# Optimization experiments

Hardware: AMD Instinct MI355X
Metric: run time of the kernel (lower is better)

Reference implementation:

```python
"""Hybrid decoder block with parallel head groups (Hymba-style integration).

One layer:
  h   = RMSNorm(x)
  P   = h @ W_in        single combined projection, columns partitioned among
                        the stick-breaking group (q, k, v) and the GLA group
                        (q, k, v, low-rank gate stage 1, output gate)
  o_A = stick-breaking attention over 8 heads (head dim 64), strictly causal
  o_B = chunked gated linear attention over 4 heads (dk 64, dv 128)
  each group output is RMS-normalised per head (GLA additionally swish-gated),
  concatenated over head groups -> W_out -> residual add
  h   = RMSNorm(x); ConvFFN: up-proj -> causal depthwise conv (width 3)
        -> SiLU-gated product -> down-proj -> residual add
  final RMSNorm.
Inputs: x (BATCH, SEQ, D_MODEL) float32 plus per-layer stacked weights.
Output: (BATCH, SEQ, D_MODEL).
"""
import jax, jax.numpy as jnp
from jax import lax
import numpy as np

D_MODEL = 1024
BATCH = 32
SEQ = 2048
DEPTH = 1

SB_HEAD_DIM = 64
SB_WIDTH = D_MODEL // 2
SB_HEADS = SB_WIDTH // SB_HEAD_DIM
GLA_HEADS = 4
GLA_WIDTH = D_MODEL - SB_WIDTH
GLA_DV = GLA_WIDTH // GLA_HEADS
GLA_DK = GLA_DV // 2
GLA_KEY_WIDTH = GLA_HEADS * GLA_DK
GLA_GATE_RANK = 16
GLA_GATE_NORMALIZER = 16.0
GLA_CHUNK = 64
Q_BLOCK = 128
D_FF = 2816
CONV_WIDTH = 3
EPS = 1e-6

IN_SPLITS = (SB_WIDTH, SB_WIDTH, SB_WIDTH,
             GLA_KEY_WIDTH, GLA_KEY_WIDTH, GLA_WIDTH,
             GLA_GATE_RANK, GLA_WIDTH)
IN_COLS = sum(IN_SPLITS)


def rms_norm(x, g):
    xf = x.astype(jnp.float32)
    y = xf * lax.rsqrt(jnp.mean(xf * xf, axis=-1, keepdims=True) + EPS)
    return (y * g.astype(jnp.float32)).astype(x.dtype)


def head_rms_norm(o, g):
    B, H, S, d = o.shape
    of = o.astype(jnp.float32)
    of = of * lax.rsqrt(jnp.mean(of * of, axis=-1, keepdims=True) + EPS)
    of = jnp.transpose(of, (0, 2, 1, 3)).reshape(B, S, H * d)
    return (of * g.astype(jnp.float32)).astype(o.dtype)


def to_heads(t, n_heads):
    B, S, W = t.shape
    return jnp.transpose(t.reshape(B, S, n_heads, W // n_heads), (0, 2, 1, 3))


def stick_breaking_attention(q, k, v):
    """q, k, v: (B, H, S, d). A[t,s] = beta_ts * prod_{s<j<t}(1 - beta_tj), s < t."""
    B, H, S, d = q.shape
    scale = d ** -0.5
    outs = []
    for i in range(S // Q_BLOCK):
        q0 = i * Q_BLOCK
        kn = q0 + Q_BLOCK
        z = jnp.einsum('bhqd,bhkd->bhqk', q[:, :, q0:kn], k[:, :, :kn]).astype(jnp.float32) * scale
        t_idx = q0 + jnp.arange(Q_BLOCK)[:, None]
        s_idx = jnp.arange(kn)[None, :]
        strict = s_idx < t_idx
        log1m = jnp.where(strict, -jax.nn.softplus(z), 0.0)
        after = lax.cumsum(log1m, axis=3, reverse=True) - log1m
        w = jnp.where(strict, jnp.exp(jax.nn.log_sigmoid(z) + after), 0.0)
        outs.append(jnp.einsum('bhqk,bhkd->bhqd', w.astype(v.dtype), v[:, :, :kn]))
    return jnp.concatenate(outs, axis=2)


def gla_chunked(q, k, v, log_a):
    """q, k, log_a: (B, H, S, dk); v: (B, H, S, dv).
    S_t = diag(a_t) S_{t-1} + k_t^T v_t ; o_t = q_t S_t (inclusive of t)."""
    B, H, S, dk = q.shape
    dv = v.shape[-1]
    C = GLA_CHUNK
    N = S // C
    f32 = jnp.float32
    qf = q.astype(f32).reshape(B, H, N, C, dk) * (dk ** -0.5)
    kf = k.astype(f32).reshape(B, H, N, C, dk)
    vf = v.astype(f32).reshape(B, H, N, C, dv)
    b = jnp.cumsum(log_a.astype(f32).reshape(B, H, N, C, dk), axis=3)
    b_last = b[:, :, :, -1:, :]
    q_dec = qf * jnp.exp(b)
    k_inv = kf * jnp.exp(-b)
    k_end = kf * jnp.exp(b_last - b)
    causal = jnp.tril(jnp.ones((C, C), dtype=f32))
    attn = jnp.einsum('bhnik,bhnjk->bhnij', q_dec, k_inv) * causal
    o_intra = jnp.einsum('bhnij,bhnjv->bhniv', attn, vf)
    chunk_kv = jnp.einsum('bhnck,bhncv->bhnkv', k_end, vf)
    decay = jnp.exp(b_last[:, :, :, 0, :])

    def step(state, inp):
        kv_n, dec_n = inp
        return dec_n[..., None] * state + kv_n, state

    init = jnp.zeros((B, H, dk, dv), dtype=f32)
    _, prev = lax.scan(step, init, (jnp.moveaxis(chunk_kv, 2, 0), jnp.moveaxis(decay, 2, 0)))
    prev = jnp.moveaxis(prev, 0, 2)
    o_inter = jnp.einsum('bhnck,bhnkv->bhncv', q_dec, prev)
    return (o_intra + o_inter).reshape(B, H, S, dv).astype(v.dtype)


def causal_depthwise_conv(u, w, bias):
    S = u.shape[1]
    up = jnp.pad(u, ((0, 0), (CONV_WIDTH - 1, 0), (0, 0)))
    out = bias
    for tap in range(CONV_WIDTH):
        out = out + w[tap] * up[:, tap:tap + S]
    return out


def setup_inputs(seed: int = 0) -> dict:
    key = jax.random.key(seed)
    ks = jax.random.split(key, 16)
    nrm = lambda k, shape, s: jax.random.normal(k, shape, dtype=jnp.float32) * s
    gain = lambda k, shape: 1.0 + 0.02 * jax.random.normal(k, shape, dtype=jnp.float32)
    return {
        "x": nrm(ks[0], (BATCH, SEQ, D_MODEL), 1.0),
        "attn_norm_g": gain(ks[1], (DEPTH, D_MODEL)),
        "w_in": nrm(ks[2], (DEPTH, D_MODEL, IN_COLS), D_MODEL ** -0.5),
        "w_gate_up": nrm(ks[3], (DEPTH, GLA_GATE_RANK, GLA_KEY_WIDTH), GLA_GATE_RANK ** -0.5),
        "b_gate_up": nrm(ks[4], (DEPTH, GLA_KEY_WIDTH), 0.1),
        "sb_out_g": gain(ks[5], (DEPTH, SB_WIDTH)),
        "gla_out_g": gain(ks[6], (DEPTH, GLA_WIDTH)),
        "w_out": nrm(ks[7], (DEPTH, D_MODEL, D_MODEL), D_MODEL ** -0.5),
        "ffn_norm_g": gain(ks[8], (DEPTH, D_MODEL)),
        "w_ffn_up": nrm(ks[9], (DEPTH, D_MODEL, 2 * D_FF), D_MODEL ** -0.5),
        "conv_w": nrm(ks[10], (DEPTH, CONV_WIDTH, 2 * D_FF), CONV_WIDTH ** -0.5),
        "conv_b": nrm(ks[11], (DEPTH, 2 * D_FF), 0.01),
        "w_ffn_down": nrm(ks[12], (DEPTH, D_FF, D_MODEL), D_FF ** -0.5),
        "final_norm_g": gain(ks[13], (D_MODEL,)),
    }


def reference(x, attn_norm_g, w_in, w_gate_up, b_gate_up, sb_out_g, gla_out_g, w_out,
              ffn_norm_g, w_ffn_up, conv_w, conv_b, w_ffn_down, final_norm_g):
    offsets = list(np.cumsum(IN_SPLITS)[:-1])
    for l in range(DEPTH):
        h = rms_norm(x, attn_norm_g[l])
        proj = h @ w_in[l]
        sb_q, sb_k, sb_v, g_q, g_k, g_v, g_lr, g_og = jnp.split(proj, offsets, axis=-1)

        o_sb = stick_breaking_attention(to_heads(sb_q, SB_HEADS), to_heads(sb_k, SB_HEADS),
                                        to_heads(sb_v, SB_HEADS))
        o_sb = head_rms_norm(o_sb, sb_out_g[l])

        log_a = jax.nn.log_sigmoid((g_lr @ w_gate_up[l] + b_gate_up[l]).astype(jnp.float32)) / GLA_GATE_NORMALIZER
        o_gla = gla_chunked(to_heads(g_q, GLA_HEADS), to_heads(g_k, GLA_HEADS),
                            to_heads(g_v, GLA_HEADS), to_heads(log_a, GLA_HEADS))
        o_gla = head_rms_norm(o_gla, gla_out_g[l]) * jax.nn.silu(g_og)

        x = x + jnp.concatenate([o_sb, o_gla], axis=-1) @ w_out[l]

        h = rms_norm(x, ffn_norm_g[l])
        u = causal_depthwise_conv(h @ w_ffn_up[l], conv_w[l], conv_b[l])
        a, val = jnp.split(u, 2, axis=-1)
        x = x + (jax.nn.silu(a) * val) @ w_ffn_down[l]
    return rms_norm(x, final_norm_g)
```

## Files before the change

### kernel.hip

```cpp
#include <hip/hip_runtime.h>
#include <hip/hip_cooperative_groups.h>
#include <cstdio>
#include <cstdint>
namespace cg = cooperative_groups;

#define DI __device__ __forceinline__
#define LAS __attribute__((address_space(3)))
typedef unsigned short bf16_t;
typedef short bf16x8 __attribute__((ext_vector_type(8)));
typedef short s16x4 __attribute__((ext_vector_type(4)));
typedef float f32x4 __attribute__((ext_vector_type(4)));
typedef float f32x2 __attribute__((ext_vector_type(2)));
typedef float f32x16 __attribute__((ext_vector_type(16)));
typedef unsigned u32x4 __attribute__((ext_vector_type(4)));
typedef unsigned u32x2 __attribute__((ext_vector_type(2)));
typedef __bf16 bf16x2_t __attribute__((ext_vector_type(2)));

constexpr int T = 65536, SEQ = 2048, NB = 32, D = 1024;
constexpr int PP = 3072;
constexpr int Q_OFF = 0, K_OFF = 512, V_OFF = 1024, GQ_OFF = 1536, GK_OFF = 1792, GV_OFF = 2048, OG_OFF = 2560;
constexpr int N1 = 3328;
constexpr int DFF = 2816, NU = 5632;
constexpr float EPS = 1e-6f;
constexpr float LOG2E = 1.4426950408889634f;
constexpr float QSCALE = 0.125f * LOG2E;

constexpr size_t MiB = 1u << 20;
constexpr size_t WS_CTL = 0;
constexpr size_t WS_SSQ2 = 256 * 1024, WS_SSQ3 = 512 * 1024, WS_RSTD1 = 768 * 1024;
constexpr size_t WS_QK0 = 1 * MiB;
constexpr size_t WS_WIN = 2 * MiB, WS_WOUT = 9 * MiB, WS_WUP = 11 * MiB, WS_WDN = 22 * MiB;
constexpr size_t WS_HHEAD = 28 * MiB, WS_HTAIL = 39 * MiB;
constexpr size_t WS_XB = 64 * MiB;
constexpr size_t WS_PROJ = 192 * MiB;
constexpr size_t WS_B2 = 576 * MiB;
constexpr size_t WS_OCAT = 640 * MiB;
constexpr size_t WS_G = 192 * MiB;
constexpr size_t WS_END = 768 * MiB;

constexpr int GEMM_LDS = 131072;
constexpr int HALO_OFF = GEMM_LDS;
constexpr int MISC_OFF = HALO_OFF + 10240;
constexpr int LDS_BYTES = 147456;

DI unsigned cvt_pk_bf16(float lo, float hi) { f32x2 v = {lo, hi}; bf16x2_t b = __builtin_convertvector(v, bf16x2_t); return __builtin_bit_cast(unsigned, b); }
DI float bf2f(unsigned short v) { return __uint_as_float(((unsigned)v) << 16); }
DI float bflo(unsigned w) { return __uint_as_float(w << 16); }
// ... 290 lines not shown
                    for (int c = 0; c < 4; ++c) o[c] = a[c] * v[c] * __builtin_amdgcn_rcpf(1.f + fexp2(-a[c] * LOG2E));
                    acc[ai][0][m][n] = o; pa = ca; pv = cv;
                    asm volatile("" : "+v"(acc[ai][0][m][n]));
                }
            }
        }
#pragma unroll
        for (int ai = 0; ai < 2; ++ai)
#pragma unroll
            for (int m = 0; m < 4; ++m) { const f32x4 v0 = acc[ai][0][m][0], v1 = acc[ai][0][m][1];
                u32x4 w; w.x = cvt_pk_bf16(v0[0], v0[1]); w.y = cvt_pk_bf16(v0[2], v0[3]); w.z = cvt_pk_bf16(v1[0], v1[1]); w.w = cvt_pk_bf16(v1[2], v1[3]);
                *(u32x4*)(g + (size_t)(row0 + ai * 128 + m * 16) * DFF + ch) = w; }
    }
};

struct Args {
    const float* x; const float* attn_g; const float* w_in; const float* w_gate_up; const float* b_gate_up; const float* sb_g; const float* gla_g; const float* w_out;
    const float* ffn_g; const float* w_up; const float* conv_w; const float* conv_b; const float* w_down; const float* final_g;
    float* out; unsigned char* ws; int ph_lo, ph_hi, coop, pad;
};

DI void tr_item(const float* src, int ldsrc, const float* gain, float cscale, bf16_t* dst, int lddst, LAS float* scr, int lane) {
#pragma unroll 8
    for (int i = 0; i < 32; ++i) { const int kk = 2 * i + (lane >> 5); float v = src[(size_t)kk * ldsrc + (lane & 31)] * cscale; if (gain) v *= gain[kk]; scr[kk * 33 + (lane & 31)] = v; }
    asm volatile("s_waitcnt lgkmcnt(0)" ::: "memory");
    const int c = lane & 7;
#pragma unroll
    for (int j = 0; j < 4; ++j) { const int n = (lane >> 3) + 8 * j; const LAS float* s = scr + (8 * c) * 33 + n;
        u32x4 o; o.x = cvt_pk_bf16(s[0 * 33], s[1 * 33]); o.y = cvt_pk_bf16(s[2 * 33], s[3 * 33]); o.z = cvt_pk_bf16(s[4 * 33], s[5 * 33]); o.w = cvt_pk_bf16(s[6 * 33], s[7 * 33]);
        *(u32x4*)(dst + (size_t)n * lddst + 8 * c) = o; }
// ... 66 lines not shown
    const int i = lane & 15;
    const LAS unsigned char* p = base + (row0 + (i >> 2)) * pitchB + (cbase + 4 * (i & 3)) * 2;
    return __builtin_amdgcn_ds_read_tr16_b64_v4i16((LAS s16x4*)p);
#else
    const LAS unsigned char* p = base + row0 * pitchB + (cbase + (lane & 15)) * 2;
    s16x4 r;
    r[0] = *(const LAS short*)(p); r[1] = *(const LAS short*)(p + pitchB); r[2] = *(const LAS short*)(p + 2 * pitchB); r[3] = *(const LAS short*)(p + 3 * pitchB);
    return r;
#endif
}
DI bf16x8 cat8(s16x4 lo, s16x4 hi) { return __builtin_shufflevector(lo, hi, 0, 1, 2, 3, 4, 5, 6, 7); }
DI bf16x8 pack8(float a0, float a1, float a2, float a3, float a4, float a5, float a6, float a7) {
    u32x4 w; w.x = cvt_pk_bf16(a0, a1); w.y = cvt_pk_bf16(a2, a3); w.z = cvt_pk_bf16(a4, a5); w.w = cvt_pk_bf16(a6, a7); return __builtin_bit_cast(bf16x8, w);
}

constexpr int VPITCH = 144;
DI void sb_wave(const bf16_t* proj, bf16_t* ocat, const float* sbg, int b, int h, int q0, LAS unsigned char* vl, int lane) {
    const int r32 = lane & 31, h2 = lane >> 5;
    const size_t rowbase = (size_t)b * SEQ;
    bf16x8 qf[4];
    { const bf16_t* qp = proj + (rowbase + q0 + r32) * PP + Q_OFF + h * 64 + 8 * h2;
#pragma unroll
      for (int s = 0; s < 4; ++s) qf[s] = *(const bf16x8*)(qp + 16 * s); }
    f32x16 o0, o1;
#pragma unroll
    for (int r = 0; r < 16; ++r) { o0[r] = 0.f; o1[r] = 0.f; }
    float carry = 0.f;
    const int grp = (lane >> 4) & 1;
    bf16x8 kn[4]; u32x4 vn0, vn1, vn2, vn3;
    { const int k0 = q0;
      const bf16_t* kp = proj + (rowbase + k0 + r32) * PP + K_OFF + h * 64 + 8 * h2;
#pragma unroll
      for (int s = 0; s < 4; ++s) kn[s] = *(const bf16x8*)(kp + 16 * s);
      const bf16_t* vp = proj + (rowbase + k0 + (lane >> 1)) * PP + V_OFF + h * 64 + 32 * (lane & 1);
      vn0 = *(const u32x4*)(vp); vn1 = *(const u32x4*)(vp + 8); vn2 = *(const u32x4*)(vp + 16); vn3 = *(const u32x4*)(vp + 24); }
    for (int kt = q0 >> 5; kt >= 0; --kt) {
        const int k0 = kt * 32; const bool diag = (k0 == q0);
        bf16x8 kf[4];
#pragma unroll
        for (int s = 0; s < 4; ++s) kf[s] = kn[s];
        { LAS unsigned char* dp = vl + (lane >> 1) * VPITCH + 64 * (lane & 1);
          *(LAS u32x4*)(dp) = vn0; *(LAS u32x4*)(dp + 16) = vn1; *(LAS u32x4*)(dp + 32) = vn2; *(LAS u32x4*)(dp + 48) = vn3; }
        if (kt > 0) {
            const int k1 = k0 - 32;
            const bf16_t* kp = proj + (rowbase + k1 + r32) * PP + K_OFF + h * 64 + 8 * h2;
#pragma unroll
            for (int s = 0; s < 4; ++s) kn[s] = *(const bf16x8*)(kp + 16 * s);
            const bf16_t* vp = proj + (rowbase + k1 + (lane >> 1)) * PP + V_OFF + h * 64 + 32 * (lane & 1);
            vn0 = *(const u32x4*)(vp); vn1 = *(const u32x4*)(vp + 8); vn2 = *(const u32x4*)(vp + 16); vn3 = *(const u32x4*)(vp + 24);
        }
        f32x16 z;
#pragma unroll
        for (int r = 0; r < 16; ++r) z[r] = 0.f;
#pragma unroll
        for (int s = 0; s < 4; ++s) z = __builtin_amdgcn_mfma_f32_32x32x16_bf16(kf[s], qf[s], z, 0, 0, 0);
        float L[16];
#pragma unroll
        for (int r = 0; r < 16; ++r) {
            const float zz = z[r];
            float l = -(fmaxf(zz, 0.f) + flog2(1.f + fexp2(-fabsf(zz))));
            if (diag) { const int kvl = (r & 3) + 8 * (r >> 2) + 4 * h2; if (kvl >= r32) l = 0.f; }
            L[r] = l;
        }
        float sg[4], ps[4];
#pragma unroll
        for (int gi = 0; gi < 4; ++gi) { sg[gi] = (L[4 * gi] + L[4 * gi + 1]) + (L[4 * gi + 2] + L[4 * gi + 3]); ps[gi] = __shfl_xor(sg[gi], 32); }
        float e[4]; float run = 0.f;
#pragma unroll
        for (int gi = 3; gi >= 0; --gi) {
            const float hi = h2 ? sg[gi] : ps[gi], lo = h2 ? ps[gi] : sg[gi];
            const float e_hi = run; run += hi; const float e_lo = run; run += lo;
            e[gi] = h2 ? e_hi : e_lo;
        }
        float w[16];
#pragma unroll
        for (int gi = 0; gi < 4; ++gi) {
            float A = carry + e[gi];
#pragma unroll
            for (int j = 3; j >= 0; --j) {
                const int r = 4 * gi + j;
                float wv = fexp2(z[r] + L[r] + A);
                if (diag) { const int kvl = j + 8 * gi + 4 * h2; if (kvl >= r32) wv = 0.f; }
                w[r] = wv; A += L[r];
            }
        }
        carry += run;
        asm volatile("s_waitcnt lgkmcnt(0)" ::: "memory");
#pragma unroll
        for (int s = 0; s < 2; ++s) {
            const bf16x8 pf = pack8(w[8 * s], w[8 * s + 1], w[8 * s + 2], w[8 * s + 3], w[8 * s + 4], w[8 * s + 5], w[8 * s + 6], w[8 * s + 7]);
            const bf16x8 va = cat8(gather4(vl, VPITCH, 16 * s + 4 * h2, 16 * grp, lane), gather4(vl, VPITCH, 16 * s + 8 + 4 * h2, 16 * grp, lane));
            const bf16x8 vb = cat8(gather4(vl, VPITCH, 16 * s + 4 * h2, 32 + 16 * grp, lane), gather4(vl, VPITCH, 16 * s + 8 + 4 * h2, 32 + 16 * grp, lane));
            o0 = __builtin_amdgcn_mfma_f32_32x32x16_bf16(va, pf, o0, 0, 0, 0);
            o1 = __builtin_amdgcn_mfma_f32_32x32x16_bf16(vb, pf, o1, 0, 0, 0);
        }
        asm volatile("s_waitcnt lgkmcnt(0)" ::: "memory");
        if (__all(carry < -160.f)) break;
    }
    float ss = 0.f;
#pragma unroll
    for (int r = 0; r < 16; ++r) ss += o0[r] * o0[r] + o1[r] * o1[r];
    ss += __shfl_xor(ss, 32);
    const float rs = 1.0f / sqrtf(ss * (1.0f / 64.0f) + EPS);
    bf16_t* op = ocat + (rowbase + q0 + r32) * D + h * 64;
#pragma unroll
    for (int dt = 0; dt < 2; ++dt)
#pragma unroll
        for (int gi = 0; gi < 4; ++gi) {
            const int d = 32 * dt + 8 * gi + 4 * h2; const f32x4 gg = *(const f32x4*)(sbg + h * 64 + d);
            const f32x16& o = dt ? o1 : o0;
            u32x2 wv; wv.x = cvt_pk_bf16(o[4 * gi] * rs * gg[0], o[4 * gi + 1] * rs * gg[1]); wv.y = cvt_pk_bf16(o[4 * gi + 2] * rs * gg[2], o[4 * gi + 3] * rs * gg[3]);
            *(u32x2*)(op + d) = wv;
        }
}

constexpr int GP = 144, GVP = 272;
constexpr int G_QD = 0, G_KI = 64 * GP, G_KE = 2 * 64 * GP, G_V = 3 * 64 * GP, G_DEC = G_V + 64 * GVP, G_SSQ = G_DEC + 256, G_END = G_SSQ + 8 * 64 * 4;
DI void gla_unit(const Args& a, int b, int h, LAS unsigned char* lds) {
    const int tid = threadIdx.x, lane = tid & 63, w = tid >> 6, c = lane & 15, g = lane >> 4;
    const bf16_t* proj = (const bf16_t*)(a.ws + WS_PROJ); const float* b2 = (const float*)(a.ws + WS_B2); bf16_t* ocat = (bf16_t*)(a.ws + WS_OCAT);
    const size_t rowbase = (size_t)b * SEQ;
    f32x4 S[4];
#pragma unroll
    for (int dt = 0; dt < 4; ++dt) S[dt] = (f32x4){0.f, 0.f, 0.f, 0.f};
    const int si = tid >> 3, sc8 = (tid & 7) * 8, sv16 = (tid & 7) * 16;
    const f32x4 gg = *(const f32x4*)(a.gla_g + h * 128 + 16 * w + 4 * g);
    float s00;
    {
        const float* qk0 = (const float*)(a.ws + WS_QK0) + b * 512;
        const float rs1 = ((const float*)(a.ws + WS_RSTD1))[rowbase];
        s00 = wave_sum(qk0[h * 64 + lane] * qk0[256 + h * 64 + lane]) * rs1 * rs1 * 0.125f;
    }
    u32x4 pqv, pkv, pv0, pv1; f32x4 pba, pbb, pla, plb; u32x2 pog[4];
#define GLA_LOAD(nn) do { const size_t t0_ = rowbase + 64 * (nn), row_ = t0_ + si; \
        pqv = *(const u32x4*)(proj + row_ * PP + GQ_OFF + h * 64 + sc8); pkv = *(const u32x4*)(proj + row_ * PP + GK_OFF + h * 64 + sc8); \
        pba = *(const f32x4*)(b2 + row_ * 256 + h * 64 + sc8); pbb = *(const f32x4*)(b2 + row_ * 256 + h * 64 + sc8 + 4); \
        pla = *(const f32x4*)(b2 + (t0_ + 63) * 256 + h * 64 + sc8); plb = *(const f32x4*)(b2 + (t0_ + 63) * 256 + h * 64 + sc8 + 4); \
        pv0 = *(const u32x4*)(proj + row_ * PP + GV_OFF + h * 128 + sv16); pv1 = *(const u32x4*)(proj + row_ * PP + GV_OFF + h * 128 + sv16 + 8); \
        _Pragma("unroll") for (int it_ = 0; it_ < 4; ++it_) pog[it_] = *(const u32x2*)(proj + (t0_ + 16 * it_ + c) * PP + OG_OFF + h * 128 + 16 * w + 4 * g); } while (0)
    GLA_LOAD(0);
    for (int n = 0; n < 32; ++n) {
        const size_t t0 = rowbase + 64 * n;
        u32x2 ogw[4];
        {
            const u32x4 qv = pqv, kv = pkv; const f32x4 ba = pba, bb = pbb, la = pla, lb = plb; const u32x4 v0 = pv0, v1 = pv1;
#pragma unroll
            for (int it = 0; it < 4; ++it) ogw[it] = pog[it];
            float qd[8], ki[8], ke[8];
#pragma unroll
            for (int j = 0; j < 4; ++j) {
                const unsigned qw = qv[j], kw = kv[j];
                const float bl = (2 * j < 4) ? ba[2 * j] : bb[2 * j - 4], bh = (2 * j + 1 < 4) ? ba[2 * j + 1] : bb[2 * j + 1 - 4];
                const float ll = (2 * j < 4) ? la[2 * j] : lb[2 * j - 4], lh = (2 * j + 1 < 4) ? la[2 * j + 1] : lb[2 * j + 1 - 4];
                qd[2 * j] = bflo(qw) * 0.125f * fexp2(bl); qd[2 * j + 1] = bfhi(qw) * 0.125f * fexp2(bh);
                ki[2 * j] = bflo(kw) * fexp2(-bl);         ki[2 * j + 1] = bfhi(kw) * fexp2(-bh);
                ke[2 * j] = bflo(kw) * fexp2(ll - bl);     ke[2 * j + 1] = bfhi(kw) * fexp2(lh - bh);
            }
            *(LAS bf16x8*)(lds + G_QD + si * GP + sc8 * 2) = pack8(qd[0], qd[1], qd[2], qd[3], qd[4], qd[5], qd[6], qd[7]);
            *(LAS bf16x8*)(lds + G_KI + si * GP + sc8 * 2) = pack8(ki[0], ki[1], ki[2], ki[3], ki[4], ki[5], ki[6], ki[7]);
            *(LAS bf16x8*)(lds + G_KE + si * GP + sc8 * 2) = pack8(ke[0], ke[1], ke[2], ke[3], ke[4], ke[5], ke[6], ke[7]);
            *(LAS u32x4*)(lds + G_V + si * GVP + sv16 * 2) = v0; *(LAS u32x4*)(lds + G_V + si * GVP + sv16 * 2 + 16) = v1;
            if (si == 0) { LAS float* dp = (LAS float*)(lds + G_DEC) + sc8;
#pragma unroll
                for (int j = 0; j < 4; ++j) { dp[j] = fexp2(la[j]); dp[4 + j] = fexp2(lb[j]); } }
        }
        if (n + 1 < 32) GLA_LOAD(n + 1);
        __syncthreads();
        bf16x8 vT[2], Sb[2];
#pragma unroll
        for (int s = 0; s < 2; ++s) {
            vT[s] = cat8(gather4(lds + G_V, GVP, 32 * s + 4 * g, 16 * w, lane), gather4(lds + G_V, GVP, 32 * s + 16 + 4 * g, 16 * w, lane));
            Sb[s] = pack8(S[2 * s][0], S[2 * s][1], S[2 * s][2], S[2 * s][3], S[2 * s + 1][0], S[2 * s + 1][1], S[2 * s + 1][2], S[2 * s + 1][3]);
        }
        f32x4 o[4];
#pragma unroll
        for (int it = 0; it < 4; ++it) {
            const LAS unsigned char* qrow = lds + G_QD + (16 * it + c) * GP;
            const bf16x8 qn0 = *(const LAS bf16x8*)(qrow + 16 * g), qn1 = *(const LAS bf16x8*)(qrow + 64 + 16 * g);
            f32x4 P[4];
#pragma unroll
            for (int jt = 0; jt < 4; ++jt) {
                P[jt] = (f32x4){0.f, 0.f, 0.f, 0.f};
                if (jt <= it) {
                    const LAS unsigned char* krow = lds + G_KI + (16 * jt + c) * GP;
                    const bf16x8 k0 = *(const LAS bf16x8*)(krow + 16 * g), k1 = *(const LAS bf16x8*)(krow + 64 + 16 * g);
                    P[jt] = __builtin_amdgcn_mfma_f32_16x16x32_bf16(k0, qn0, P[jt], 0, 0, 0);
                    P[jt] = __builtin_amdgcn_mfma_f32_16x16x32_bf16(k1, qn1, P[jt], 0, 0, 0);
                    if (jt == it) {
#pragma unroll
                        for (int r = 0; r < 4; ++r) if (4 * g + r > c) P[jt][r] = 0.f;
                        if (it == 0 && n == 0 && lane == 0) P[jt][0] = s00;
// ... 3 lines not shown
            f32x4 acc = {0.f, 0.f, 0.f, 0.f};
            { const bf16x8 pb = pack8(P[0][0], P[0][1], P[0][2], P[0][3], P[1][0], P[1][1], P[1][2], P[1][3]);
              acc = __builtin_amdgcn_mfma_f32_16x16x32_bf16(vT[0], pb, acc, 0, 0, 0); }
            if (it >= 2) { const bf16x8 pb = pack8(P[2][0], P[2][1], P[2][2], P[2][3], P[3][0], P[3][1], P[3][2], P[3][3]);
              acc = __builtin_amdgcn_mfma_f32_16x16x32_bf16(vT[1], pb, acc, 0, 0, 0); }
#pragma unroll
            for (int s = 0; s < 2; ++s) {
                const s16x4 qa = *(const LAS s16x4*)(qrow + (32 * s + 4 * g) * 2), qb = *(const LAS s16x4*)(qrow + (32 * s + 16 + 4 * g) * 2);
                acc = __builtin_amdgcn_mfma_f32_16x16x32_bf16(Sb[s], cat8(qa, qb), acc, 0, 0, 0);
            }
            o[it] = acc;
        }
#pragma unroll
        for (int dt = 0; dt < 4; ++dt) {
            const f32x4 dec = *(const LAS f32x4*)(lds + G_DEC + (16 * dt + 4 * g) * 4);
            f32x4 sacc = S[dt] * dec;
#pragma unroll
            for (int s = 0; s < 2; ++s) {
                const bf16x8 ka = cat8(gather4(lds + G_KE, GP, 32 * s + 4 * g, 16 * dt, lane), gather4(lds + G_KE, GP, 32 * s + 16 + 4 * g, 16 * dt, lane));
                sacc = __builtin_amdgcn_mfma_f32_16x16x32_bf16(ka, vT[s], sacc, 0, 0, 0);
            }
            S[dt] = sacc;
        }
#pragma unroll
        for (int it = 0; it < 4; ++it) {
            float s = (o[it][0] * o[it][0] + o[it][1] * o[it][1]) + (o[it][2] * o[it][2] + o[it][3] * o[it][3]);
            s += __shfl_xor(s, 16); s += __shfl_xor(s, 32);
            if (g == 0) ((LAS float*)(lds + G_SSQ))[w * 64 + 16 * it + c] = s;
        }
        __syncthreads();
#pragma unroll
        for (int it = 0; it < 4; ++it) {
            const int i = 16 * it + c; float tot = 0.f;
#pragma unroll
            for (int ww = 0; ww < 8; ++ww) tot += ((const LAS float*)(lds + G_SSQ))[ww * 64 + i];
            const float rs = 1.0f / sqrtf(tot * (1.0f / 128.0f) + EPS);
            const size_t row = t0 + i;
            float og[4] = {bflo(ogw[it].x), bfhi(ogw[it].x), bflo(ogw[it].y), bfhi(ogw[it].y)};
            float ov[4];
#pragma unroll
            for (int r = 0; r < 4; ++r) { const float sl = og[r] * __builtin_amdgcn_rcpf(1.f + fexp2(-og[r] * LOG2E)); ov[r] = o[it][r] * rs * gg[r] * sl; }
            u32x2 wv; wv.x = cvt_pk_bf16(ov[0], ov[1]); wv.y = cvt_pk_bf16(ov[2], ov[3]);
            *(u32x2*)(ocat + row * D + 512 + h * 128 + 16 * w + 4 * g) = wv;
        }
    }
    __syncthreads();
}

DI void phase_mix(const Args& a, LAS unsigned char* lds, int cidx = 0) {
    const int tid = threadIdx.x, lane = tid & 63, w = tid >> 6;
    unsigned* ctr = (unsigned*)(a.ws + WS_CTL) + 64 * cidx;
    volatile LAS unsigned* sh = (volatile LAS unsigned*)(lds + MISC_OFF);
    constexpr int NGLA = NB * 4, NSB = NB * 8 * 8, NUNIT = NGLA + NSB;
    for (;;) {
        if (tid == 0) sh[0] = atomicAdd(ctr, 1u);
        __syncthreads();
        const int u = (int)sh[0];
        __syncthreads();
        if (u >= NUNIT) break;
        if (u < NGLA) { gla_unit(a, u >> 2, u & 3, lds); }
        else {
            const int v = u - NGLA, bh = v >> 3, qb = 7 - (v & 7);
            sb_wave((const bf16_t*)(a.ws + WS_PROJ), (bf16_t*)(a.ws + WS_OCAT), a.sb_g, bh >> 3, bh & 7, qb * 256 + 32 * w, lds + w * 8192, lane);
        }
    }
}

DI void phase_fix(const Args& a) {
    const float* hh = (const float*)(a.ws + WS_HHEAD); const float* ht = (const float*)(a.ws + WS_HTAIL); bf16_t* g = (bf16_t*)(a.ws + WS_G);
    constexpr int PER = 2 * 704;
    for (int it = blockIdx.x * 512 + threadIdx.x; it < 256 * PER; it += gridDim.x * 512) {
        const int pm = it / PER, rem = it % PER, rr = rem / 704, ch = (rem % 704) * 4;
        if ((pm & 7) == 0) continue;
        const int j = ch >> 7, wv = ch & 127, pa = 256 * j + wv, pv = pa + 128;
        const float* t0 = ht + ((size_t)(pm - 1) * 2) * NU; const float* t1 = t0 + NU; const float* h0 = hh + ((size_t)pm * 2) * NU; const float* h1 = h0 + NU;
        const float *m2 = rr == 0 ? t0 : t1, *m1 = rr == 0 ? t1 : h0, *m0 = rr == 0 ? h0 : h1;
// ... 39 lines not shown
        cg::this_grid().sync(); phase_prep(a, lds);
#endif
    }
    SEAM(0);
    if (IN(1)) {
        pg8::Gemm g{(const bf16_t*)(a.ws + WS_XB), (const bf16_t*)(a.ws + WS_WIN), T, N1, D}; pg8::StaticOrder S; S.init(T, N1, G, cu);
        Epi1 E{(bf16_t*)(a.ws + WS_PROJ), (float*)(a.ws + WS_B2), (const float*)(a.ws + WS_RSTD1), a.b_gate_up};
        pg8::gemm_phase<Epi1, pg8::StaticOrder>(lds, g, S, E);
#ifdef PROBE_G1
        cg::this_grid().sync(); pg8::gemm_phase<Epi1, pg8::StaticOrder>(lds, g, S, E);
#endif
    }
    SEAM(1);
    if (IN(2)) { phase_mix(a, lds);
#ifdef PROBE_MIX2
        cg::this_grid().sync(); phase_mix(a, lds, 1);
#endif
    }
    SEAM(2);
    if (IN(3)) {
        pg8::Gemm g{(const bf16_t*)(a.ws + WS_OCAT), (const bf16_t*)(a.ws + WS_WOUT), T, D, D}; pg8::StaticOrder S; S.init(T, D, G, cu);
        EpiRes<true> E{a.x, a.out, (bf16_t*)(a.ws + WS_XB), (float*)(a.ws + WS_SSQ2)};
        pg8::gemm_phase<EpiRes<true>, pg8::StaticOrder>(lds, g, S, E);
    }
    SEAM(3);
    if (IN(4)) {
        pg8::Gemm g{(const bf16_t*)(a.ws + WS_XB), (const bf16_t*)(a.ws + WS_WUP), T, NU, D}; pg8::StaticOrder S; S.init(T, NU, G, cu);
        Epi3 E{(bf16_t*)(a.ws + WS_G), (const float*)(a.ws + WS_SSQ2), a.conv_w, a.conv_b, (float*)(a.ws + WS_HHEAD), (float*)(a.ws + WS_HTAIL), (LAS float*)(lds + HALO_OFF)};
        pg8::gemm_phase<Epi3, pg8::StaticOrder>(lds, g, S, E);
#ifdef PROBE_G3
        cg::this_grid().sync(); pg8::gemm_phase<Epi3, pg8::StaticOrder>(lds, g, S, E);
#endif
    }
    SEAM(4);
    if (IN(5)) { phase_fix(a); }
    SEAM(5);
    if (IN(6)) {
        pg8::Gemm g{(const bf16_t*)(a.ws + WS_G), (const bf16_t*)(a.ws + WS_WDN), T, D, DFF}; pg8::StaticOrder S; S.init(T, D, G, cu);
        EpiRes<false> E{a.out, a.out, nullptr, (float*)(a.ws + WS_SSQ3)};
        pg8::gemm_phase<EpiRes<false>, pg8::StaticOrder>(lds, g, S, E);
    }
    SEAM(6);
    if (IN(7)) { phase_final(a); }
#undef IN
#undef SEAM
}

#ifndef ONE_LAUNCH
#define ONE_LAUNCH 1
#endif
extern "C" void kernel_launch(void* const* d_in, const int* in_sizes, int n_in, void* d_out, int out_size, void* d_ws, size_t ws_size, hipStream_t stream) {
    static int grid = 0;
    if (grid == 0) {
        if (n_in != 14 || ws_size < WS_END) { fprintf(stderr, "kernel_launch: unexpected inputs (n_in %d, ws %zu)\n", n_in, ws_size); grid = -1; return; }
        int dev = 0, cus = 0, per_cu = 0;
        hipGetDevice(&dev); hipDeviceGetAttribute(&cus, hipDeviceAttributeMultiprocessorCount, dev);
        if (hipFuncSetAttribute((const void*)fwd, hipFuncAttributeMaxDynamicSharedMemorySize, LDS_BYTES) != hipSuccess) { fprintf(stderr, "kernel_launch: hipFuncSetAttribute failed\n"); grid = -1; return; }
        hipOccupancyMaxActiveBlocksPerMultiprocessor(&per_cu, (const void*)fwd, 512, LDS_BYTES);
// ... 22 lines not shown
```

Measured before the change: 2.380 ms.

## Fuse final RMSNorm into down-proj epilogue and rework SB and GLA inner loops

Adds an epilogue for the down-projection GEMM that reduces row sums of squares across column tiles. It exchanges them through global memory with per-row-block counters and spin-waits, then applies the final RMSNorm in place, removing the separate final phase and one grid sync when the grid is 256 CTAs. Stick-breaking attention now uses multiplicative sigmoid products instead of log-space sums plus exponentials, which cuts transcendental work but risks underflow differences. GLA is unrolled two chunks at a time with double-buffered prefetch, applies decay after the state update, precomputes the SiLU output gate, drops the KE buffer, and swaps __syncthreads for raw barriers. The work-unit counter fetch is also prefetched. The spin-wait relies on all 256 CTAs being co-resident.

Measured after the change: 2.270 ms. 1.05x faster.

```diff
diff --git a/kernel.hip b/kernel.hip
--- a/kernel.hip
+++ b/kernel.hip
@@ -31,6 +31,7 @@
 constexpr size_t WS_QK0 = 1 * MiB;
 constexpr size_t WS_WIN = 2 * MiB, WS_WOUT = 9 * MiB, WS_WUP = 11 * MiB, WS_WDN = 22 * MiB;
 constexpr size_t WS_HHEAD = 28 * MiB, WS_HTAIL = 39 * MiB;
+constexpr size_t WS_XCH = 50 * MiB;
 constexpr size_t WS_XB = 64 * MiB;
 constexpr size_t WS_PROJ = 192 * MiB;
 constexpr size_t WS_B2 = 576 * MiB;
@@ -351,6 +352,65 @@
     }
 };
 
+
+struct Epi4F {
+    static constexpr bool PERM = true;
+    const float* base; float* out; const float* gfin; float* xbuf; unsigned* cnt; LAS float* scr;
+    DI void operator()(Acc& acc, const Unit& u, int wr, int wc, int fr, int fq) const {
+        const int tid = threadIdx.x, lane = tid & 63;
+        const int row0 = u.pm * 256 + wr * 64 + fr, col0 = u.pn * 256 + wc * 32 + 8 * fq;
+        LAS float* part = scr; LAS float* S = scr + 1024;
+#pragma unroll
+        for (int ai = 0; ai < 2; ++ai)
+#pragma unroll
+            for (int m = 0; m < 4; ++m) {
+                const size_t off = (size_t)(row0 + ai * 128 + m * 16) * D + col0; float s = 0.f;
+#pragma unroll
+                for (int bj = 0; bj < 2; ++bj) {
+                    const f32x4 b0 = *(const f32x4*)(base + off + bj * 128), b1 = *(const f32x4*)(base + off + bj * 128 + 4);
+                    const f32x4 v0 = acc[ai][bj][m][0] + b0, v1 = acc[ai][bj][m][1] + b1;
+                    acc[ai][bj][m][0] = v0; acc[ai][bj][m][1] = v1;
+                    s += (v0[0] * v0[0] + v0[1] * v0[1]) + (v0[2] * v0[2] + v0[3] * v0[3]) + (v1[0] * v1[0] + v1[1] * v1[1]) + (v1[2] * v1[2] + v1[3] * v1[3]);
+                }
+                s += __shfl_xor(s, 16); s += __shfl_xor(s, 32);
+                if (fq == 0) part[wc * 256 + ai * 128 + wr * 64 + m * 16 + fr] = s;
+                if (m & 1) asm volatile("" ::: "memory");
+            }
+        asm volatile("s_waitcnt lgkmcnt(0)" ::: "memory"); __builtin_amdgcn_s_barrier(); asm volatile("" ::: "memory");
+        unsigned* cw = cnt + 64 * u.pm;
+        if (tid < 256) {
+            const float tot = (part[tid] + part[256 + tid]) + (part[512 + tid] + part[768 + tid]);
+            __hip_atomic_store(xbuf + ((size_t)u.pm * 4 + u.pn) * 256 + tid, tot, __ATOMIC_RELAXED, __HIP_MEMORY_SCOPE_AGENT);
+            asm volatile("s_waitcnt vmcnt(0)" ::: "memory");
+            if (lane == 0) __hip_atomic_fetch_add(cw, 1u, __ATOMIC_RELAXED, __HIP_MEMORY_SCOPE_AGENT);
+        }
+        if (tid == 0) {
+            unsigned spins = 0;
+            while (__hip_atomic_load(cw, __ATOMIC_RELAXED, __HIP_MEMORY_SCOPE_AGENT) < 16u) { __builtin_amdgcn_s_sleep(2); if (++spins > (1u << 24)) break; }
+            __builtin_amdgcn_fence(__ATOMIC_ACQUIRE, "agent");
+        }
+        asm volatile("s_waitcnt vmcnt(0) lgkmcnt(0)" ::: "memory"); __builtin_amdgcn_s_barrier(); asm volatile("" ::: "memory");
+        if (tid < 256) {
+            const float* sl = xbuf + (size_t)u.pm * 4 * 256 + tid;
+            const float t = (__hip_atomic_load(sl, __ATOMIC_RELAXED, __HIP_MEMORY_SCOPE_AGENT) + __hip_atomic_load(sl + 256, __ATOMIC_RELAXED, __HIP_MEMORY_SCOPE_AGENT))
+                          + (__hip_atomic_load(sl + 512, __ATOMIC_RELAXED, __HIP_MEMORY_SCOPE_AGENT) + __hip_atomic_load(sl + 768, __ATOMIC_RELAXED, __HIP_MEMORY_SCOPE_AGENT));
+            S[tid] = 1.0f / sqrtf(t * (1.0f / D) + EPS);
+        }
+        asm volatile("s_waitcnt lgkmcnt(0)" ::: "memory"); __builtin_amdgcn_s_barrier(); asm volatile("" ::: "memory");
+        f32x4 gv[2][2];
+#pragma unroll
+        for (int bj = 0; bj < 2; ++bj) { gv[bj][0] = *(const f32x4*)(gfin + col0 + bj * 128); gv[bj][1] = *(const f32x4*)(gfin + col0 + bj * 128 + 4); }
+#pragma unroll
+        for (int ai = 0; ai < 2; ++ai)
+#pragma unroll
+            for (int m = 0; m < 4; ++m) {
+                const float rs = S[ai * 128 + wr * 64 + m * 16 + fr]; const size_t off = (size_t)(row0 + ai * 128 + m * 16) * D + col0;
+#pragma unroll
+                for (int bj = 0; bj < 2; ++bj) { *(f32x4*)(out + off + bj * 128) = acc[ai][bj][m][0] * rs * gv[bj][0]; *(f32x4*)(out + off + bj * 128 + 4) = acc[ai][bj][m][1] * rs * gv[bj][1]; }
+            }
+    }
+};
+
 struct Args {
     const float* x; const float* attn_g; const float* w_in; const float* w_gate_up; const float* b_gate_up; const float* sb_g; const float* gla_g; const float* w_out;
     const float* ffn_g; const float* w_up; const float* conv_w; const float* conv_b; const float* w_down; const float* final_g;
@@ -447,6 +507,7 @@
     u32x4 w; w.x = cvt_pk_bf16(a0, a1); w.y = cvt_pk_bf16(a2, a3); w.z = cvt_pk_bf16(a4, a5); w.w = cvt_pk_bf16(a6, a7); return __builtin_bit_cast(bf16x8, w);
 }
 
+constexpr float SB_CUT = 5.421010862427522e-20f;
 constexpr int VPITCH = 144;
 DI void sb_wave(const bf16_t* proj, bf16_t* ocat, const float* sbg, int b, int h, int q0, LAS unsigned char* vl, int lane) {
     const int r32 = lane & 31, h2 = lane >> 5;
@@ -455,10 +516,15 @@
     { const bf16_t* qp = proj + (rowbase + q0 + r32) * PP + Q_OFF + h * 64 + 8 * h2;
 #pragma unroll
       for (int s = 0; s < 4; ++s) qf[s] = *(const bf16x8*)(qp + 16 * s); }
+    f32x4 gsb[2][4];
+#pragma unroll
+    for (int dt = 0; dt < 2; ++dt)
+#pragma unroll
+        for (int gi = 0; gi < 4; ++gi) gsb[dt][gi] = *(const f32x4*)(sbg + h * 64 + 32 * dt + 8 * gi + 4 * h2);
     f32x16 o0, o1;
 #pragma unroll
     for (int r = 0; r < 16; ++r) { o0[r] = 0.f; o1[r] = 0.f; }
-    float carry = 0.f;
+    float carry = 1.f;
     const int grp = (lane >> 4) & 1;
     bf16x8 kn[4]; u32x4 vn0, vn1, vn2, vn3;
     { const int k0 = q0;
@@ -487,37 +553,32 @@
         for (int r = 0; r < 16; ++r) z[r] = 0.f;
 #pragma unroll
         for (int s = 0; s < 4; ++s) z = __builtin_amdgcn_mfma_f32_32x32x16_bf16(kf[s], qf[s], z, 0, 0, 0);
-        float L[16];
+        float om[16], be[16];
 #pragma unroll
         for (int r = 0; r < 16; ++r) {
-            const float zz = z[r];
-            float l = -(fmaxf(zz, 0.f) + flog2(1.f + fexp2(-fabsf(zz))));
-            if (diag) { const int kvl = (r & 3) + 8 * (r >> 2) + 4 * h2; if (kvl >= r32) l = 0.f; }
-            L[r] = l;
+            const float e = fexp2(fminf(z[r], 80.f)); const float rc = __builtin_amdgcn_rcpf(1.f + e);
+            float b_ = e * rc, o_ = rc;
+            if (diag) { const int kvl = (r & 3) + 8 * (r >> 2) + 4 * h2; if (kvl >= r32) { b_ = 0.f; o_ = 1.f; } }
+            be[r] = b_; om[r] = o_;
         }
         float sg[4], ps[4];
 #pragma unroll
-        for (int gi = 0; gi < 4; ++gi) { sg[gi] = (L[4 * gi] + L[4 * gi + 1]) + (L[4 * gi + 2] + L[4 * gi + 3]); ps[gi] = __shfl_xor(sg[gi], 32); }
-        float e[4]; float run = 0.f;
+        for (int gi = 0; gi < 4; ++gi) { sg[gi] = (om[4 * gi] * om[4 * gi + 1]) * (om[4 * gi + 2] * om[4 * gi + 3]); ps[gi] = __shfl_xor(sg[gi], 32); }
+        float e[4]; float run = 1.f;
 #pragma unroll
         for (int gi = 3; gi >= 0; --gi) {
             const float hi = h2 ? sg[gi] : ps[gi], lo = h2 ? ps[gi] : sg[gi];
-            const float e_hi = run; run += hi; const float e_lo = run; run += lo;
+            const float e_hi = run; run *= hi; const float e_lo = run; run *= lo;
             e[gi] = h2 ? e_hi : e_lo;
         }
         float w[16];
 #pragma unroll
         for (int gi = 0; gi < 4; ++gi) {
-            float A = carry + e[gi];
-#pragma unroll
-            for (int j = 3; j >= 0; --j) {
-                const int r = 4 * gi + j;
-                float wv = fexp2(z[r] + L[r] + A);
-                if (diag) { const int kvl = j + 8 * gi + 4 * h2; if (kvl >= r32) wv = 0.f; }
-                w[r] = wv; A += L[r];
-            }
-        }
-        carry += run;
+            float A = carry * e[gi];
+#pragma unroll
+            for (int j = 3; j >= 0; --j) { const int r = 4 * gi + j; w[r] = be[r] * A; A *= om[r]; }
+        }
+        carry *= run;
         asm volatile("s_waitcnt lgkmcnt(0)" ::: "memory");
 #pragma unroll
         for (int s = 0; s < 2; ++s) {
@@ -528,7 +589,7 @@
             o1 = __builtin_amdgcn_mfma_f32_32x32x16_bf16(vb, pf, o1, 0, 0, 0);
         }
         asm volatile("s_waitcnt lgkmcnt(0)" ::: "memory");
-        if (__all(carry < -160.f)) break;
+        if (__all(carry < SB_CUT)) break;
     }
     float ss = 0.f;
 #pragma unroll
@@ -540,7 +601,7 @@
     for (int dt = 0; dt < 2; ++dt)
 #pragma unroll
         for (int gi = 0; gi < 4; ++gi) {
-            const int d = 32 * dt + 8 * gi + 4 * h2; const f32x4 gg = *(const f32x4*)(sbg + h * 64 + d);
+            const int d = 32 * dt + 8 * gi + 4 * h2; const f32x4 gg = gsb[dt][gi];
             const f32x16& o = dt ? o1 : o0;
             u32x2 wv; wv.x = cvt_pk_bf16(o[4 * gi] * rs * gg[0], o[4 * gi + 1] * rs * gg[1]); wv.y = cvt_pk_bf16(o[4 * gi + 2] * rs * gg[2], o[4 * gi + 3] * rs * gg[3]);
             *(u32x2*)(op + d) = wv;
@@ -564,41 +625,41 @@
         const float rs1 = ((const float*)(a.ws + WS_RSTD1))[rowbase];
         s00 = wave_sum(qk0[h * 64 + lane] * qk0[256 + h * 64 + lane]) * rs1 * rs1 * 0.125f;
     }
-    u32x4 pqv, pkv, pv0, pv1; f32x4 pba, pbb, pla, plb; u32x2 pog[4];
-#define GLA_LOAD(nn) do { const size_t t0_ = rowbase + 64 * (nn), row_ = t0_ + si; \
-        pqv = *(const u32x4*)(proj + row_ * PP + GQ_OFF + h * 64 + sc8); pkv = *(const u32x4*)(proj + row_ * PP + GK_OFF + h * 64 + sc8); \
-        pba = *(const f32x4*)(b2 + row_ * 256 + h * 64 + sc8); pbb = *(const f32x4*)(b2 + row_ * 256 + h * 64 + sc8 + 4); \
-        pla = *(const f32x4*)(b2 + (t0_ + 63) * 256 + h * 64 + sc8); plb = *(const f32x4*)(b2 + (t0_ + 63) * 256 + h * 64 + sc8 + 4); \
-        pv0 = *(const u32x4*)(proj + row_ * PP + GV_OFF + h * 128 + sv16); pv1 = *(const u32x4*)(proj + row_ * PP + GV_OFF + h * 128 + sv16 + 8); \
-        _Pragma("unroll") for (int it_ = 0; it_ < 4; ++it_) pog[it_] = *(const u32x2*)(proj + (t0_ + 16 * it_ + c) * PP + OG_OFF + h * 128 + 16 * w + 4 * g); } while (0)
-    GLA_LOAD(0);
-    for (int n = 0; n < 32; ++n) {
+    u32x4 pqvA, pkvA, pv0A, pv1A, pqvB, pkvB, pv0B, pv1B; f32x4 pbaA, pbbA, pbaB, pbbB; u32x2 pogA[4], pogB[4];
+#define GLA_LOAD(nn, X) do { const size_t t0_ = rowbase + 64 * (nn), row_ = t0_ + si; \
+        pqv##X = *(const u32x4*)(proj + row_ * PP + GQ_OFF + h * 64 + sc8); pkv##X = *(const u32x4*)(proj + row_ * PP + GK_OFF + h * 64 + sc8); \
+        pba##X = *(const f32x4*)(b2 + row_ * 256 + h * 64 + sc8); pbb##X = *(const f32x4*)(b2 + row_ * 256 + h * 64 + sc8 + 4); \
+        pv0##X = *(const u32x4*)(proj + row_ * PP + GV_OFF + h * 128 + sv16); pv1##X = *(const u32x4*)(proj + row_ * PP + GV_OFF + h * 128 + sv16 + 8); \
+        _Pragma("unroll") for (int it_ = 0; it_ < 4; ++it_) pog##X[it_] = *(const u32x2*)(proj + (t0_ + 16 * it_ + c) * PP + OG_OFF + h * 128 + 16 * w + 4 * g); } while (0)
+    GLA_LOAD(0, A); GLA_LOAD(1, B);
+    for (int n2 = 0; n2 < 32; n2 += 2) {
+        { const int n = n2;
         const size_t t0 = rowbase + 64 * n;
-        u32x2 ogw[4];
+        f32x4 sil[4];
         {
-            const u32x4 qv = pqv, kv = pkv; const f32x4 ba = pba, bb = pbb, la = pla, lb = plb; const u32x4 v0 = pv0, v1 = pv1;
-#pragma unroll
-            for (int it = 0; it < 4; ++it) ogw[it] = pog[it];
-            float qd[8], ki[8], ke[8];
+            const u32x4 qv = pqvA, kv = pkvA; const f32x4 ba = pbaA, bb = pbbA; const u32x4 v0 = pv0A, v1 = pv1A;
+#pragma unroll
+            for (int it = 0; it < 4; ++it) { const float og[4] = {bflo(pogA[it].x), bfhi(pogA[it].x), bflo(pogA[it].y), bfhi(pogA[it].y)};
+#pragma unroll
+                for (int r = 0; r < 4; ++r) sil[it][r] = og[r] * __builtin_amdgcn_rcpf(1.f + fexp2(-og[r] * LOG2E)) * gg[r]; }
+            asm volatile("" : "+v"(sil[0]), "+v"(sil[1]), "+v"(sil[2]), "+v"(sil[3]));
+            float qd[8], ki[8];
 #pragma unroll
             for (int j = 0; j < 4; ++j) {
                 const unsigned qw = qv[j], kw = kv[j];
                 const float bl = (2 * j < 4) ? ba[2 * j] : bb[2 * j - 4], bh = (2 * j + 1 < 4) ? ba[2 * j + 1] : bb[2 * j + 1 - 4];
-                const float ll = (2 * j < 4) ? la[2 * j] : lb[2 * j - 4], lh = (2 * j + 1 < 4) ? la[2 * j + 1] : lb[2 * j + 1 - 4];
                 qd[2 * j] = bflo(qw) * 0.125f * fexp2(bl); qd[2 * j + 1] = bfhi(qw) * 0.125f * fexp2(bh);
                 ki[2 * j] = bflo(kw) * fexp2(-bl);         ki[2 * j + 1] = bfhi(kw) * fexp2(-bh);
-                ke[2 * j] = bflo(kw) * fexp2(ll - bl);     ke[2 * j + 1] = bfhi(kw) * fexp2(lh - bh);
             }
             *(LAS bf16x8*)(lds + G_QD + si * GP + sc8 * 2) = pack8(qd[0], qd[1], qd[2], qd[3], qd[4], qd[5], qd[6], qd[7]);
             *(LAS bf16x8*)(lds + G_KI + si * GP + sc8 * 2) = pack8(ki[0], ki[1], ki[2], ki[3], ki[4], ki[5], ki[6], ki[7]);
-            *(LAS bf16x8*)(lds + G_KE + si * GP + sc8 * 2) = pack8(ke[0], ke[1], ke[2], ke[3], ke[4], ke[5], ke[6], ke[7]);
             *(LAS u32x4*)(lds + G_V + si * GVP + sv16 * 2) = v0; *(LAS u32x4*)(lds + G_V + si * GVP + sv16 * 2 + 16) = v1;
-            if (si == 0) { LAS float* dp = (LAS float*)(lds + G_DEC) + sc8;
-#pragma unroll
-                for (int j = 0; j < 4; ++j) { dp[j] = fexp2(la[j]); dp[4 + j] = fexp2(lb[j]); } }
-        }
-        if (n + 1 < 32) GLA_LOAD(n + 1);
-        __syncthreads();
+            if (si == 63) { LAS float* dp = (LAS float*)(lds + G_DEC) + sc8;
+#pragma unroll
+                for (int j = 0; j < 4; ++j) { dp[j] = fexp2(ba[j]); dp[4 + j] = fexp2(bb[j]); } }
+        }
+        if (n + 2 < 32) GLA_LOAD(n + 2, A);
+        asm volatile("s_waitcnt lgkmcnt(0)" ::: "memory"); __builtin_amdgcn_s_barrier(); asm volatile("" ::: "memory");
         bf16x8 vT[2], Sb[2];
 #pragma unroll
         for (int s = 0; s < 2; ++s) {
@@ -608,6 +669,7 @@
         f32x4 o[4];
 #pragma unroll
         for (int it = 0; it < 4; ++it) {
+            asm volatile("" ::: "memory");
             const LAS unsigned char* qrow = lds + G_QD + (16 * it + c) * GP;
             const bf16x8 qn0 = *(const LAS bf16x8*)(qrow + 16 * g), qn1 = *(const LAS bf16x8*)(qrow + 64 + 16 * g);
             f32x4 P[4];
@@ -641,13 +703,13 @@
 #pragma unroll
         for (int dt = 0; dt < 4; ++dt) {
             const f32x4 dec = *(const LAS f32x4*)(lds + G_DEC + (16 * dt + 4 * g) * 4);
-            f32x4 sacc = S[dt] * dec;
+            f32x4 sacc = S[dt];
 #pragma unroll
             for (int s = 0; s < 2; ++s) {
-                const bf16x8 ka = cat8(gather4(lds + G_KE, GP, 32 * s + 4 * g, 16 * dt, lane), gather4(lds + G_KE, GP, 32 * s + 16 + 4 * g, 16 * dt, lane));
+                const bf16x8 ka = cat8(gather4(lds + G_KI, GP, 32 * s + 4 * g, 16 * dt, lane), gather4(lds + G_KI, GP, 32 * s + 16 + 4 * g, 16 * dt, lane));
                 sacc = __builtin_amdgcn_mfma_f32_16x16x32_bf16(ka, vT[s], sacc, 0, 0, 0);
             }
-            S[dt] = sacc;
+            S[dt] = sacc * dec;
         }
 #pragma unroll
         for (int it = 0; it < 4; ++it) {
@@ -655,7 +717,7 @@
             s += __shfl_xor(s, 16); s += __shfl_xor(s, 32);
             if (g == 0) ((LAS float*)(lds + G_SSQ))[w * 64 + 16 * it + c] = s;
         }
-        __syncthreads();
+        asm volatile("s_waitcnt lgkmcnt(0)" ::: "memory"); __builtin_amdgcn_s_barrier(); asm volatile("" ::: "memory");
 #pragma unroll
         for (int it = 0; it < 4; ++it) {
             const int i = 16 * it + c; float tot = 0.f;
@@ -663,30 +725,132 @@
             for (int ww = 0; ww < 8; ++ww) tot += ((const LAS float*)(lds + G_SSQ))[ww * 64 + i];
             const float rs = 1.0f / sqrtf(tot * (1.0f / 128.0f) + EPS);
             const size_t row = t0 + i;
-            float og[4] = {bflo(ogw[it].x), bfhi(ogw[it].x), bflo(ogw[it].y), bfhi(ogw[it].y)};
             float ov[4];
 #pragma unroll
-            for (int r = 0; r < 4; ++r) { const float sl = og[r] * __builtin_amdgcn_rcpf(1.f + fexp2(-og[r] * LOG2E)); ov[r] = o[it][r] * rs * gg[r] * sl; }
+            for (int r = 0; r < 4; ++r) ov[r] = o[it][r] * rs * sil[it][r];
             u32x2 wv; wv.x = cvt_pk_bf16(ov[0], ov[1]); wv.y = cvt_pk_bf16(ov[2], ov[3]);
             *(u32x2*)(ocat + row * D + 512 + h * 128 + 16 * w + 4 * g) = wv;
         }
+        }
+        { const int n = n2 + 1;
+        const size_t t0 = rowbase + 64 * n;
+        f32x4 sil[4];
+        {
+            const u32x4 qv = pqvB, kv = pkvB; const f32x4 ba = pbaB, bb = pbbB; const u32x4 v0 = pv0B, v1 = pv1B;
+#pragma unroll
+            for (int it = 0; it < 4; ++it) { const float og[4] = {bflo(pogB[it].x), bfhi(pogB[it].x), bflo(pogB[it].y), bfhi(pogB[it].y)};
+#pragma unroll
+                for (int r = 0; r < 4; ++r) sil[it][r] = og[r] * __builtin_amdgcn_rcpf(1.f + fexp2(-og[r] * LOG2E)) * gg[r]; }
+            asm volatile("" : "+v"(sil[0]), "+v"(sil[1]), "+v"(sil[2]), "+v"(sil[3]));
+            float qd[8], ki[8];
+#pragma unroll
+            for (int j = 0; j < 4; ++j) {
+                const unsigned qw = qv[j], kw = kv[j];
+                const float bl = (2 * j < 4) ? ba[2 * j] : bb[2 * j - 4], bh = (2 * j + 1 < 4) ? ba[2 * j + 1] : bb[2 * j + 1 - 4];
+                qd[2 * j] = bflo(qw) * 0.125f * fexp2(bl); qd[2 * j + 1] = bfhi(qw) * 0.125f * fexp2(bh);
+                ki[2 * j] = bflo(kw) * fexp2(-bl);         ki[2 * j + 1] = bfhi(kw) * fexp2(-bh);
+            }
+            *(LAS bf16x8*)(lds + G_QD + si * GP + sc8 * 2) = pack8(qd[0], qd[1], qd[2], qd[3], qd[4], qd[5], qd[6], qd[7]);
+            *(LAS bf16x8*)(lds + G_KI + si * GP + sc8 * 2) = pack8(ki[0], ki[1], ki[2], ki[3], ki[4], ki[5], ki[6], ki[7]);
+            *(LAS u32x4*)(lds + G_V + si * GVP + sv16 * 2) = v0; *(LAS u32x4*)(lds + G_V + si * GVP + sv16 * 2 + 16) = v1;
+            if (si == 63) { LAS float* dp = (LAS float*)(lds + G_DEC) + sc8;
+#pragma unroll
+                for (int j = 0; j < 4; ++j) { dp[j] = fexp2(ba[j]); dp[4 + j] = fexp2(bb[j]); } }
+        }
+        if (n + 2 < 32) GLA_LOAD(n + 2, B);
+        asm volatile("s_waitcnt lgkmcnt(0)" ::: "memory"); __builtin_amdgcn_s_barrier(); asm volatile("" ::: "memory");
+        bf16x8 vT[2], Sb[2];
+#pragma unroll
+        for (int s = 0; s < 2; ++s) {
+            vT[s] = cat8(gather4(lds + G_V, GVP, 32 * s + 4 * g, 16 * w, lane), gather4(lds + G_V, GVP, 32 * s + 16 + 4 * g, 16 * w, lane));
+            Sb[s] = pack8(S[2 * s][0], S[2 * s][1], S[2 * s][2], S[2 * s][3], S[2 * s + 1][0], S[2 * s + 1][1], S[2 * s + 1][2], S[2 * s + 1][3]);
+        }
+        f32x4 o[4];
+#pragma unroll
+        for (int it = 0; it < 4; ++it) {
+            asm volatile("" ::: "memory");
+            const LAS unsigned char* qrow = lds + G_QD + (16 * it + c) * GP;
+            const bf16x8 qn0 = *(const LAS bf16x8*)(qrow + 16 * g), qn1 = *(const LAS bf16x8*)(qrow + 64 + 16 * g);
+            f32x4 P[4];
+#pragma unroll
+            for (int jt = 0; jt < 4; ++jt) {
+                P[jt] = (f32x4){0.f, 0.f, 0.f, 0.f};
+                if (jt <= it) {
+                    const LAS unsigned char* krow = lds + G_KI + (16 * jt + c) * GP;
+                    const bf16x8 k0 = *(const LAS bf16x8*)(krow + 16 * g), k1 = *(const LAS bf16x8*)(krow + 64 + 16 * g);
+                    P[jt] = __builtin_amdgcn_mfma_f32_16x16x32_bf16(k0, qn0, P[jt], 0, 0, 0);
+                    P[jt] = __builtin_amdgcn_mfma_f32_16x16x32_bf16(k1, qn1, P[jt], 0, 0, 0);
+                    if (jt == it) {
+#pragma unroll
+                        for (int r = 0; r < 4; ++r) if (4 * g + r > c) P[jt][r] = 0.f;
+                        if (it == 0 && n == 0 && lane == 0) P[jt][0] = s00;
+                    }
+                }
+            }
+            f32x4 acc = {0.f, 0.f, 0.f, 0.f};
+            { const bf16x8 pb = pack8(P[0][0], P[0][1], P[0][2], P[0][3], P[1][0], P[1][1], P[1][2], P[1][3]);
+              acc = __builtin_amdgcn_mfma_f32_16x16x32_bf16(vT[0], pb, acc, 0, 0, 0); }
+            if (it >= 2) { const bf16x8 pb = pack8(P[2][0], P[2][1], P[2][2], P[2][3], P[3][0], P[3][1], P[3][2], P[3][3]);
+              acc = __builtin_amdgcn_mfma_f32_16x16x32_bf16(vT[1], pb, acc, 0, 0, 0); }
+#pragma unroll
+            for (int s = 0; s < 2; ++s) {
+                const s16x4 qa = *(const LAS s16x4*)(qrow + (32 * s + 4 * g) * 2), qb = *(const LAS s16x4*)(qrow + (32 * s + 16 + 4 * g) * 2);
+                acc = __builtin_amdgcn_mfma_f32_16x16x32_bf16(Sb[s], cat8(qa, qb), acc, 0, 0, 0);
+            }
+            o[it] = acc;
+        }
+#pragma unroll
+        for (int dt = 0; dt < 4; ++dt) {
+            const f32x4 dec = *(const LAS f32x4*)(lds + G_DEC + (16 * dt + 4 * g) * 4);
+            f32x4 sacc = S[dt];
+#pragma unroll
+            for (int s = 0; s < 2; ++s) {
+                const bf16x8 ka = cat8(gather4(lds + G_KI, GP, 32 * s + 4 * g, 16 * dt, lane), gather4(lds + G_KI, GP, 32 * s + 16 + 4 * g, 16 * dt, lane));
+                sacc = __builtin_amdgcn_mfma_f32_16x16x32_bf16(ka, vT[s], sacc, 0, 0, 0);
+            }
+            S[dt] = sacc * dec;
+        }
+#pragma unroll
+        for (int it = 0; it < 4; ++it) {
+            float s = (o[it][0] * o[it][0] + o[it][1] * o[it][1]) + (o[it][2] * o[it][2] + o[it][3] * o[it][3]);
+            s += __shfl_xor(s, 16); s += __shfl_xor(s, 32);
+            if (g == 0) ((LAS float*)(lds + G_SSQ))[w * 64 + 16 * it + c] = s;
+        }
+        asm volatile("s_waitcnt lgkmcnt(0)" ::: "memory"); __builtin_amdgcn_s_barrier(); asm volatile("" ::: "memory");
+#pragma unroll
+        for (int it = 0; it < 4; ++it) {
+            const int i = 16 * it + c; float tot = 0.f;
+#pragma unroll
+            for (int ww = 0; ww < 8; ++ww) tot += ((const LAS float*)(lds + G_SSQ))[ww * 64 + i];
+            const float rs = 1.0f / sqrtf(tot * (1.0f / 128.0f) + EPS);
+            const size_t row = t0 + i;
+            float ov[4];
+#pragma unroll
+            for (int r = 0; r < 4; ++r) ov[r] = o[it][r] * rs * sil[it][r];
+            u32x2 wv; wv.x = cvt_pk_bf16(ov[0], ov[1]); wv.y = cvt_pk_bf16(ov[2], ov[3]);
+            *(u32x2*)(ocat + row * D + 512 + h * 128 + 16 * w + 4 * g) = wv;
+        }
+        }
     }
     __syncthreads();
 }
 
-DI void phase_mix(const Args& a, LAS unsigned char* lds, int cidx = 0) {
+DI void phase_mix(const Args& a, LAS unsigned char* lds, int cidx = 0, int mode = 0) {
     const int tid = threadIdx.x, lane = tid & 63, w = tid >> 6;
     unsigned* ctr = (unsigned*)(a.ws + WS_CTL) + 64 * cidx;
     volatile LAS unsigned* sh = (volatile LAS unsigned*)(lds + MISC_OFF);
     constexpr int NGLA = NB * 4, NSB = NB * 8 * 8, NUNIT = NGLA + NSB;
+    unsigned nxt = 0;
+    if (tid == 0) nxt = atomicAdd(ctr, 1u);
     for (;;) {
-        if (tid == 0) sh[0] = atomicAdd(ctr, 1u);
+        if (tid == 0) sh[0] = nxt;
         __syncthreads();
         const int u = (int)sh[0];
         __syncthreads();
         if (u >= NUNIT) break;
-        if (u < NGLA) { gla_unit(a, u >> 2, u & 3, lds); }
-        else {
+        if (tid == 0) nxt = atomicAdd(ctr, 1u);
+        if (u < NGLA) { if (mode != 1) gla_unit(a, u >> 2, u & 3, lds); }
+        else if (mode != 2) {
             const int v = u - NGLA, bh = v >> 3, qb = 7 - (v & 7);
             sb_wave((const bf16_t*)(a.ws + WS_PROJ), (bf16_t*)(a.ws + WS_OCAT), a.sb_g, bh >> 3, bh & 7, qb * 256 + 32 * w, lds + w * 8192, lane);
         }
@@ -756,7 +920,7 @@
     SEAM(1);
     if (IN(2)) { phase_mix(a, lds);
 #ifdef PROBE_MIX2
-        cg::this_grid().sync(); phase_mix(a, lds, 1);
+        cg::this_grid().sync(); phase_mix(a, lds, 1, PROBE_MIX2);
 #endif
     }
     SEAM(2);
@@ -777,13 +941,21 @@
     SEAM(4);
     if (IN(5)) { phase_fix(a); }
     SEAM(5);
+    const bool fused_final = (G == 256) && a.coop;
     if (IN(6)) {
         pg8::Gemm g{(const bf16_t*)(a.ws + WS_G), (const bf16_t*)(a.ws + WS_WDN), T, D, DFF}; pg8::StaticOrder S; S.init(T, D, G, cu);
-        EpiRes<false> E{a.out, a.out, nullptr, (float*)(a.ws + WS_SSQ3)};
-        pg8::gemm_phase<EpiRes<false>, pg8::StaticOrder>(lds, g, S, E);
-    }
-    SEAM(6);
-    if (IN(7)) { phase_final(a); }
+        if (fused_final) {
+            Epi4F E{a.out, a.out, a.final_g, (float*)(a.ws + WS_XCH), (unsigned*)(a.ws + WS_CTL) + 4096, (LAS float*)(lds + HALO_OFF)};
+            pg8::gemm_phase<Epi4F, pg8::StaticOrder>(lds, g, S, E);
+        } else {
+            EpiRes<false> E{a.out, a.out, nullptr, (float*)(a.ws + WS_SSQ3)};
+            pg8::gemm_phase<EpiRes<false>, pg8::StaticOrder>(lds, g, S, E);
+        }
+    }
+    if (!fused_final) {
+        SEAM(6);
+        if (IN(7)) { phase_final(a); }
+    }
 #undef IN
 #undef SEAM
 }
```
